# Kernel optimization log

Hardware: AMD Instinct MI355X
Metric: run time of the kernel (lower is better)

## Reference

```python
"""Hybrid bidirectional encoder layer (Hymba-style parallel head groups), one shared weight set applied to two request groups.

Per layer (sandwich RMSNorm + adaLN shift/scale/gate from a per-sequence conditioning vector c):
  x <- x + 1/2 * gate1 * RMSNorm_post(SwiGLU_1(mod(RMSNorm_pre(x))))
  x <- x + gate2 * RMSNorm_post(W_out [PoolMixer(z_pool) | BiRWKV7(z_rwkv)]),  z = mod(RMSNorm_pre(x)) @ W_in
  x <- x + 1/2 * gate3 * RMSNorm_post(SwiGLU_2(mod(RMSNorm_pre(x))))
Inputs: x_prompt (BATCH, SEQ, D_MODEL), x_sample (DEC_BATCH, DEC_SEQ, D_MODEL),
        c_prompt (BATCH, D_MODEL), c_sample (DEC_BATCH, D_MODEL), weights with leading DEPTH axis.
Outputs: (y_prompt (BATCH, SEQ, D_MODEL), y_sample (DEC_BATCH, DEC_SEQ, D_MODEL)).
"""
import jax, jax.numpy as jnp
from jax import lax

D_MODEL = 1024
BATCH = 8
SEQ = 4096
DEPTH = 1
DEC_BATCH = 8
DEC_SEQ = 8192

D_POOL = D_MODEL // 2
D_RWKV = D_MODEL - D_POOL
POOL_WINDOWS = (2, 4, 8, 16)
N_POOL_GROUPS = len(POOL_WINDOWS)
POOL_GROUP = D_POOL // N_POOL_GROUPS
HEAD_DIM = 64
N_HEADS = D_RWKV // HEAD_DIM
R_DECAY = 64
R_AAA = 64
R_GATE = 160
N_DIR = 2
D_FF = 2816
P_RWKV = 3 * D_RWKV + N_DIR * R_DECAY + N_DIR * R_AAA + R_GATE
P_IN = D_POOL + P_RWKV
N_MOD = 9
RMS_EPS = 1e-6
GN_EPS = 64e-5
L2_EPS = 1e-12


def rmsnorm(x, g):
    x32 = x.astype(jnp.float32)
    y = x32 * lax.rsqrt(jnp.mean(x32 * x32, axis=-1, keepdims=True) + RMS_EPS) * g.astype(jnp.float32)
    return y.astype(x.dtype)


def modulate(h, shift, scale):
    return h * (1 + scale) + shift


def swiglu(h, w1, w3, w2):
    return (jax.nn.silu(h @ w1) * (h @ w3)) @ w2


def token_shift(z, mu):
    prev = jnp.pad(z[:, :-1], ((0, 0), (1, 0), (0, 0)))
    nxt = jnp.pad(z[:, 1:], ((0, 0), (0, 1), (0, 0)))
    return z + (0.5 * (prev + nxt) - z) * mu


def pool_mixer(z, pool_w, pool_scale):
    B, T, _ = z.shape
    z = z.astype(jnp.float32)
    cs = jnp.concatenate([jnp.zeros((B, 1, D_POOL), jnp.float32), jnp.cumsum(z, axis=1)], axis=1)
    t = jnp.arange(T)
    outs = []
    for gi, win in enumerate(POOL_WINDOWS):
        sl = slice(gi * POOL_GROUP, (gi + 1) * POOL_GROUP)
        lo = jnp.clip(t - win // 2, 0, T)
        hi = jnp.clip(t + win // 2, 0, T)
        csg = cs[..., sl]
        wsum = jnp.take(csg, hi, axis=1) - jnp.take(csg, lo, axis=1)
        count = (hi - lo).astype(jnp.float32)[None, :, None]
        outs.append(wsum / count - z[..., sl])
    p = jnp.stack(outs, axis=2)
    p = jnp.einsum('btgc,gcd->btgd', p, pool_w.astype(jnp.float32))
    return p.reshape(B, T, D_POOL) * pool_scale.astype(jnp.float32)


def wkv_scan(r, decay, k, v, kk, a, reverse):
    B, T, H, N = r.shape
    xs = tuple(jnp.moveaxis(t_, 1, 0) for t_ in (r, decay, k, v, -kk, kk * a))

    def step(S, inp):
        r_t, w_t, k_t, v_t, na_t, b_t = inp
        sa = jnp.einsum('bhvk,bhk->bhv', S, na_t)
        S = S * w_t[:, :, None, :] + sa[..., None] * b_t[:, :, None, :] + v_t[..., None] * k_t[:, :, None, :]
        y = jnp.einsum('bhvk,bhk->bhv', S, r_t)
        return S, y

    S0 = jnp.zeros((B, H, N, N), jnp.float32)
    _, y = lax.scan(step, S0, xs, reverse=reverse)
    return jnp.moveaxis(y, 0, 1)


def rwkv7_mixer(z, w0, w2, a0, a2, g2, k_k, k_a, r_k, lnx_g, lnx_b):
    B, T, _ = z.shape
    f32 = jnp.float32
    z = z.astype(f32)
    hd = lambda t_: t_.reshape(t_.shape[:-1] + (N_HEADS, HEAD_DIM))
    r = hd(z[..., 0:D_RWKV])
    k = hd(z[..., D_RWKV:2 * D_RWKV])
    v = hd(z[..., 2 * D_RWKV:3 * D_RWKV])
    o = 3 * D_RWKV
    zw = (z[..., o:o + R_DECAY], z[..., o + R_DECAY:o + 2 * R_DECAY])
    o += 2 * R_DECAY
    za = (z[..., o:o + R_AAA], z[..., o + R_AAA:o + 2 * R_AAA])
    o += 2 * R_AAA
    zg = z[..., o:o + R_GATE]
    kkh = hd(k_k.astype(f32))
    kah = hd(k_a.astype(f32))
    rkh = hd(r_k.astype(f32))
    kk = k * kkh
    kk = kk / jnp.maximum(jnp.sqrt(jnp.sum(kk * kk, axis=-1, keepdims=True)), L2_EPS)
    ys = []
    bonus = []
    for d in range(N_DIR):
        w_log = -jax.nn.softplus(-(w0[d].astype(f32) + jnp.tanh(zw[d]) @ w2[d].astype(f32))) - 0.5
        decay = hd(jnp.exp(-jnp.exp(w_log)))
        a = hd(jax.nn.sigmoid(a0[d].astype(f32) + za[d] @ a2[d].astype(f32)))
        k_d = k * (1 + (a - 1) * kah)
        ys.append(wkv_scan(r, decay, k_d, v, kk, a, reverse=(d == 1)))
        bonus.append(jnp.sum(r * k_d * rkh, axis=-1, keepdims=True) * v)
    y = ys[0] + ys[1]
    mean = jnp.mean(y, axis=-1, keepdims=True)
    var = jnp.mean(jnp.square(y - mean), axis=-1, keepdims=True)
    y = (y - mean) * lax.rsqrt(var + GN_EPS) * hd(lnx_g.astype(f32)) + hd(lnx_b.astype(f32))
    g = jax.nn.sigmoid(zg) @ g2.astype(f32)
    return (y + bonus[0] + bonus[1]).reshape(B, T, D_RWKV) * g


def encoder_layer(x, c, ada_w, ada_b, n1_pre, n1_post, f1_w1, f1_w3, f1_w2,
                  nm_pre, nm_post, w_in, shift_mu, pool_w, pool_scale,
                  w0, w2, a0, a2, g2, k_k, k_a, r_k, lnx_g, lnx_b, w_out,
                  n2_pre, n2_post, f2_w1, f2_w3, f2_w2):
    B = x.shape[0]
    mod = (jax.nn.silu(c) @ ada_w + ada_b).reshape(B, N_MOD, D_MODEL)[:, :, None, :]
    h = modulate(rmsnorm(x, n1_pre), mod[:, 0], mod[:, 1])
    x = x + 0.5 * mod[:, 2] * rmsnorm(swiglu(h, f1_w1, f1_w3, f1_w2), n1_post)
    h = modulate(rmsnorm(x, nm_pre), mod[:, 3], mod[:, 4])
    z = h @ w_in
    zp = z[..., :D_POOL]
    zr = token_shift(z[..., D_POOL:], shift_mu)
    m = jnp.concatenate([pool_mixer(zp, pool_w, pool_scale),
                         rwkv7_mixer(zr, w0, w2, a0, a2, g2, k_k, k_a, r_k, lnx_g, lnx_b)], axis=-1)
    m = m.astype(x.dtype) @ w_out
    x = x + mod[:, 5] * rmsnorm(m, nm_post)
    h = modulate(rmsnorm(x, n2_pre), mod[:, 6], mod[:, 7])
    x = x + 0.5 * mod[:, 8] * rmsnorm(swiglu(h, f2_w1, f2_w3, f2_w2), n2_post)
    return x


def encoder_trunk(x, c, params):
    for i in range(DEPTH):
        x = encoder_layer(x, c, *[p[i] for p in params])
    return x


def setup_inputs(seed: int = 0) -> dict:
    key = jax.random.key(seed)
    ks = iter(jax.random.split(key, 48))
    f32 = jnp.float32
    nrm = lambda shape, scale: scale * jax.random.normal(next(ks), shape, f32)
    L, D, F = DEPTH, D_MODEL, D_FF
    return {
        "x_prompt": nrm((BATCH, SEQ, D), 1.0),
        "x_sample": nrm((DEC_BATCH, DEC_SEQ, D), 1.0),
        "c_prompt": nrm((BATCH, D), 1.0),
        "c_sample": nrm((DEC_BATCH, D), 1.0),
        "ada_w": nrm((L, D, N_MOD * D), 0.5 * D ** -0.5),
        "ada_b": nrm((L, N_MOD * D), 0.01),
        "n1_pre": 1.0 + nrm((L, D), 0.05),
        "n1_post": 1.0 + nrm((L, D), 0.05),
        "f1_w1": nrm((L, D, F), D ** -0.5),
        "f1_w3": nrm((L, D, F), D ** -0.5),
        "f1_w2": nrm((L, F, D), F ** -0.5),
        "nm_pre": 1.0 + nrm((L, D), 0.05),
        "nm_post": 1.0 + nrm((L, D), 0.05),
        "w_in": nrm((L, D, P_IN), D ** -0.5),
        "shift_mu": jax.random.uniform(next(ks), (L, P_RWKV), f32),
        "pool_w": nrm((L, N_POOL_GROUPS, POOL_GROUP, POOL_GROUP), POOL_GROUP ** -0.5),
        "pool_scale": 1.0 + nrm((L, D_POOL), 0.1),
        "w0": -1.0 + nrm((L, N_DIR, D_RWKV), 0.5),
        "w2": nrm((L, N_DIR, R_DECAY, D_RWKV), R_DECAY ** -0.5),
        "a0": nrm((L, N_DIR, D_RWKV), 0.5),
        "a2": nrm((L, N_DIR, R_AAA, D_RWKV), 0.5 * R_AAA ** -0.5),
        "g2": nrm((L, R_GATE, D_RWKV), R_GATE ** -0.5),
        "k_k": 0.85 + nrm((L, D_RWKV), 0.05),
        "k_a": 1.0 + nrm((L, D_RWKV), 0.05),
        "r_k": nrm((L, D_RWKV), 0.5),
        "lnx_g": 1.0 + nrm((L, D_RWKV), 0.05),
        "lnx_b": nrm((L, D_RWKV), 0.01),
        "w_out": nrm((L, D, D), D ** -0.5),
        "n2_pre": 1.0 + nrm((L, D), 0.05),
        "n2_post": 1.0 + nrm((L, D), 0.05),
        "f2_w1": nrm((L, D, F), D ** -0.5),
        "f2_w3": nrm((L, D, F), D ** -0.5),
        "f2_w2": nrm((L, F, D), F ** -0.5),
    }


def reference(x_prompt, x_sample, c_prompt, c_sample, ada_w, ada_b, n1_pre, n1_post, f1_w1, f1_w3, f1_w2,
              nm_pre, nm_post, w_in, shift_mu, pool_w, pool_scale,
              w0, w2, a0, a2, g2, k_k, k_a, r_k, lnx_g, lnx_b, w_out,
              n2_pre, n2_post, f2_w1, f2_w3, f2_w2):
    params = (ada_w, ada_b, n1_pre, n1_post, f1_w1, f1_w3, f1_w2,
              nm_pre, nm_post, w_in, shift_mu, pool_w, pool_scale,
              w0, w2, a0, a2, g2, k_k, k_a, r_k, lnx_g, lnx_b, w_out,
              n2_pre, n2_post, f2_w1, f2_w3, f2_w2)
    y_prompt = encoder_trunk(x_prompt, c_prompt, params)
    y_sample = encoder_trunk(x_sample, c_sample, params)
    return (y_prompt, y_sample)
```

## Files before the change

### kernel.hip

```cpp
#include <hip/hip_runtime.h>
#include <hip/hip_cooperative_groups.h>
#include <cstdio>
namespace cg = cooperative_groups;

#ifndef ONE_LAUNCH
#define ONE_LAUNCH 1
#endif

typedef unsigned short bf16_t;
typedef short bf16x8 __attribute__((ext_vector_type(8)));
typedef float f32x4 __attribute__((ext_vector_type(4)));
typedef float f32x2 __attribute__((ext_vector_type(2)));
#define LAS __attribute__((address_space(3)))

constexpr int D = 1024, FF = 2816, NTOK = 98304, NPROMPT = 32768, ZLD = 2560, PINW = 2464;
constexpr int NTHR = 512;
constexpr int SMEM_BYTES = 162048;

struct Params {
  const float *x_prompt, *x_sample, *c_prompt, *c_sample, *ada_w, *ada_b, *n1_pre, *n1_post, *f1_w1, *f1_w3, *f1_w2,
      *nm_pre, *nm_post, *w_in, *shift_mu, *pool_w, *pool_scale, *w0, *w2, *a0, *a2, *g2, *k_k, *k_a, *r_k, *lnx_g, *lnx_b,
      *w_out, *n2_pre, *n2_post, *f2_w1, *f2_w3, *f2_w2;
  float* out;
  char* ws;
};
#define PREF const __attribute__((address_space(4))) Params&
constexpr size_t al256(size_t b) { return (b + 255) & ~(size_t)255; }
constexpr size_t OFF_W13A = 0;
constexpr size_t OFF_W13B = OFF_W13A + al256((size_t)2 * FF * D * 2);
constexpr size_t OFF_W2A = OFF_W13B + al256((size_t)2 * FF * D * 2);
constexpr size_t OFF_W2B = OFF_W2A + al256((size_t)D * FF * 2);
constexpr size_t OFF_WINT = OFF_W2B + al256((size_t)D * FF * 2);
constexpr size_t OFF_WOUTT = OFF_WINT + al256((size_t)ZLD * D * 2);
constexpr size_t OFF_MOD = OFF_WOUTT + al256((size_t)D * D * 2);
constexpr size_t OFF_SBON = OFF_MOD + al256((size_t)16 * 9216 * 4);
constexpr size_t OFF_RH = OFF_SBON + al256((size_t)NTOK * 16 * 4);
constexpr size_t OFF_RY = OFF_RH + al256((size_t)NTOK * D * 2);
constexpr size_t OFF_RU = OFF_RY + al256((size_t)NTOK * D * 2);
constexpr size_t WS_NEED = OFF_RU + al256((size_t)NTOK * FF * 2);
#define P_W13A ((bf16_t*)(p.ws + OFF_W13A))
#define P_W13B ((bf16_t*)(p.ws + OFF_W13B))
#define P_W2A ((bf16_t*)(p.ws + OFF_W2A))
#define P_W2B ((bf16_t*)(p.ws + OFF_W2B))
#define P_WINT ((bf16_t*)(p.ws + OFF_WINT))
#define P_WOUTT ((bf16_t*)(p.ws + OFF_WOUTT))
#define P_MOD ((float*)(p.ws + OFF_MOD))
#define P_SBON ((float*)(p.ws + OFF_SBON))
#define P_RH ((bf16_t*)(p.ws + OFF_RH))
#define P_RY ((bf16_t*)(p.ws + OFF_RY))
#define P_RU ((bf16_t*)(p.ws + OFF_RU))

typedef __bf16 bf16x2_t __attribute__((ext_vector_type(2)));
__device__ __forceinline__ unsigned cvt_pk_bf16(float lo, float hi) {
  f32x2 v = {lo, hi};
  bf16x2_t b = __builtin_convertvector(v, bf16x2_t);
  return __builtin_bit_cast(unsigned, b);
}
__device__ __forceinline__ float bf_lo(unsigned u) { return __uint_as_float(u << 16); }
__device__ __forceinline__ float bf_hi(unsigned u) { return __uint_as_float(u & 0xffff0000u); }
__device__ __forceinline__ float bf2f(bf16_t b) { return __uint_as_float(((unsigned)b) << 16); }
__device__ __forceinline__ void unpack8(uint4 v, float* o) {
  o[0] = bf_lo(v.x); o[1] = bf_hi(v.x); o[2] = bf_lo(v.y); o[3] = bf_hi(v.y);
  o[4] = bf_lo(v.z); o[5] = bf_hi(v.z); o[6] = bf_lo(v.w); o[7] = bf_hi(v.w);
}
__device__ __forceinline__ uint4 pack8(const float* o) {
  uint4 v; v.x = cvt_pk_bf16(o[0], o[1]); v.y = cvt_pk_bf16(o[2], o[3]); v.z = cvt_pk_bf16(o[4], o[5]); v.w = cvt_pk_bf16(o[6], o[7]);
  return v;
}
__device__ __forceinline__ float sigmoidf_(float x) { return __builtin_amdgcn_rcpf(1.f + __expf(-x)); }
template <int CTRL> __device__ __forceinline__ float dpp_f(float x) {
  return __int_as_float(__builtin_amdgcn_update_dpp(0, __float_as_int(x), CTRL, 0xf, 0xf, false));
}
__device__ __forceinline__ float row16_sum(float x) {
  x += dpp_f<0x128>(x); x += dpp_f<0x124>(x); x += dpp_f<0x122>(x); x += dpp_f<0x121>(x);
  return x;
}
template <class T> __device__ __forceinline__ T sel(bool c, T a, T b) { return c ? a : b; }
__device__ __forceinline__ int opaque_tid_w(int wid) {
  int l;
  asm volatile("v_mbcnt_lo_u32_b32 %0, -1, 0\n\tv_mbcnt_hi_u32_b32 %0, -1, %0" : "=v"(l));
  return wid * 64 + l;
}
#define opaque_tid() opaque_tid_w(wid_u)
__device__ __forceinline__ float wave_sum(float v) {
  v = row16_sum(v);
  const float a = __int_as_float(__builtin_amdgcn_readlane(__float_as_int(v), 0)), b = __int_as_float(__builtin_amdgcn_readlane(__float_as_int(v), 16));
  const float c = __int_as_float(__builtin_amdgcn_readlane(__float_as_int(v), 32)), d = __int_as_float(__builtin_amdgcn_readlane(__float_as_int(v), 48));
  return (a + b) + (c + d);
}
__device__ __forceinline__ float quad_sum(float x) { x += dpp_f<0xB1>(x); x += dpp_f<0x4E>(x); return x; }
__device__ __forceinline__ int seq_start(int s) { return s < 8 ? s * 4096 : NPROMPT + (s - 8) * 8192; }
__device__ __forceinline__ void row_seq(int row, int& s, int& t, int& T) {
  if (row < NPROMPT) { s = row >> 12; t = row & 4095; T = 4096; }
  else { int r = row - NPROMPT; s = 8 + (r >> 13); t = r & 8191; T = 8192; }
}

__device__ __forceinline__ void tr_tile(const float* __restrict__ src, int ldsrc, int k0, int n0, int nvalid, bf16_t* __restrict__ dst, int ldd,
                        int kdst0, int mode, float* sm, const int tid) {
#pragma unroll
  for (int i = 0; i < 2; ++i) {
    const int r = (tid >> 4) + 32 * i, c = (tid & 15) * 4;
    float4 v = make_float4(0.f, 0.f, 0.f, 0.f);
    if (n0 + c < nvalid) v = *(const float4*)(src + (size_t)(k0 + r) * ldsrc + n0 + c);
    float* d = sm + r * 65 + c;
    d[0] = v.x; d[1] = v.y; d[2] = v.z; d[3] = v.w;
  }
  __syncthreads();
  {
    const int n = tid >> 3, kc = (tid & 7) * 8;
    float o[8];
#pragma unroll
    for (int j = 0; j < 8; ++j) o[j] = sm[(kc + j) * 65 + n];
    int nn = n0 + n, drow;
    if (mode == 0) drow = nn;
    else drow = 32 * (nn >> 4) + (nn & 15) + (mode == 2 ? 16 : 0);
    *(uint4*)(dst + (size_t)drow * ldd + kdst0 + k0 + kc) = pack8(o);
  }
  __syncthreads();
}

__device__ __forceinline__ void prep_phase(PREF p, char* smem, const int wid_u) {
  float* sm = (float*)smem;
  const int tid = opaque_tid();
  constexpr int N_MOD = 144, N_EFF = 128, N_W13 = 4 * 704, N_W2 = 2 * 704, N_WIN = 640, N_WOUT = 128;
  constexpr int TOTAL = N_MOD + N_EFF + N_W13 + N_W2 + N_WIN + N_WOUT;
  for (int item = blockIdx.x; item < TOTAL; item += gridDim.x) {
    int it = item;
    if (it < N_MOD) {
      const int j0 = it * 64;
      float* sc = sm;
      float* red = sm + 16384;
      for (int idx = tid; idx < 16384; idx += NTHR) {
        const int s = idx >> 10, k = idx & 1023;
        const float* cp_ = p.c_prompt; const float* cs_ = p.c_sample;
        const float c = s < 8 ? cp_[s * 1024 + k] : cs_[(s - 8) * 1024 + k];
        sc[idx] = c / (1.f + __expf(-c));
      }
      __syncthreads();
      const int col = tid & 63, kg = tid >> 6;
      float acc[16];
#pragma unroll
      for (int s = 0; s < 16; ++s) acc[s] = 0.f;
      for (int k = kg * 128; k < kg * 128 + 128; ++k) {
        const float w = p.ada_w[(size_t)k * 9216 + j0 + col];
#pragma unroll
        for (int s = 0; s < 16; ++s) acc[s] += sc[s * 1024 + k] * w;
      }
#pragma unroll
      for (int s = 0; s < 16; ++s) red[(kg * 16 + s) * 64 + col] = acc[s];
      __syncthreads();
      for (int o = tid; o < 1024; o += NTHR) {
        const int s = o >> 6, c2 = o & 63;
        float v = p.ada_b[j0 + c2];
#pragma unroll
        for (int g = 0; g < 8; ++g) v += red[(g * 16 + s) * 64 + c2];
        P_MOD[s * 9216 + j0 + c2] = v;
      }
      __syncthreads();
      continue;
    }
    it -= N_MOD;
    if (it < N_EFF) {
      const int g = it >> 5, itile = (it >> 4) & 1, ntile = it & 15;
      float* As = sm;
      float* Bs = sm + 64 * 129;
      for (int idx = tid; idx < 64 * 128; idx += NTHR) {
        const int i = idx >> 7, j = idx & 127;
        As[i * 129 + j] = p.pool_w[((size_t)g * 128 + itile * 64 + i) * 128 + j] * p.pool_scale[g * 128 + j];
      }
      for (int idx = tid; idx < 128 * 64; idx += NTHR) {
        const int j = idx >> 6, nn = idx & 63;
        Bs[j * 65 + nn] = p.w_out[(size_t)(g * 128 + j) * 1024 + ntile * 64 + nn];
      }
      __syncthreads();
      const int i = tid >> 3, nn0 = (tid & 7) * 8;
      float acc[8];
#pragma unroll
      for (int q = 0; q < 8; ++q) acc[q] = 0.f;
      for (int j = 0; j < 128; ++j) {
        const float a = As[i * 129 + j];
#pragma unroll
        for (int q = 0; q < 8; ++q) acc[q] += a * Bs[j * 65 + nn0 + q];
      }
#pragma unroll
      for (int q = 0; q < 8; ++q)
        P_WOUTT[(size_t)(ntile * 64 + nn0 + q) * 1024 + g * 128 + itile * 64 + i] = (bf16_t)(cvt_pk_bf16(acc[q], 0.f) & 0xffff);
      __syncthreads();
      continue;
    }
    it -= N_EFF;
    if (it < N_W13) {
      const int which = it / 704, r = it % 704;
      const int kt = r / 44, ntl = r % 44;
      const float* src = sel(which < 2, sel(which == 0, p.f1_w1, p.f1_w3), sel(which == 2, p.f2_w1, p.f2_w3));
      bf16_t* dst = sel(which < 2, P_W13A, P_W13B);
      tr_tile(src, FF, kt * 64, ntl * 64, FF, dst, D, 0, (which & 1) ? 2 : 1, sm, tid);
      continue;
    }
    it -= N_W13;
    if (it < N_W2) {
      const int which = it / 704, r = it % 704;
      const int kt = r / 16, ntl = r % 16;
      tr_tile(sel(which != 0, p.f2_w2, p.f1_w2), D, kt * 64, ntl * 64, D, sel(which != 0, P_W2B, P_W2A), FF, 0, 0, sm, tid);
      continue;
    }
    it -= N_W2;
    if (it < N_WIN) {
      const int kt = it / 40, ntl = it % 40;
      tr_tile(p.w_in, PINW, kt * 64, ntl * 64, PINW, P_WINT, D, 0, 0, sm, tid);
      continue;
    }
    it -= N_WIN;
    {
      const int kt = it / 16, ntl = it % 16;
      tr_tile(p.w_out + (size_t)512 * 1024, D, kt * 64, ntl * 64, D, P_WOUTT, D, 512, 0, sm, tid);
    }
  }
}

template <int MODE>
__device__ __forceinline__ void row_phase(const float* __restrict__ xp, const float* __restrict__ xs, float* __restrict__ xout,
                          const bf16_t* __restrict__ y, bf16_t* __restrict__ h, const float* __restrict__ mod,
                          const float* __restrict__ npost, const float* __restrict__ npre, int gate_idx, float cgate, int shift_idx, const int wid_u) {
  const int tid_ = opaque_tid();
  const int lane = tid_ & 63;
  const int gw = blockIdx.x * 8 + (tid_ >> 6), GW = gridDim.x * 8;
  for (int chunk = gw; chunk < NTOK / 16; chunk += GW) {
    const int row0 = chunk * 16;
    int s, t, T;
    row_seq(row0, s, t, T);
    const float* md = mod + s * 9216;
    f32x4 Am[4], Bm[4], Gm[4];
#pragma unroll
    for (int i = 0; i < 4; ++i) {
      const int c = i * 256 + lane * 4;
      if (MODE != 2) {
        f32x4 np = *(const f32x4*)(npre + c), sc = *(const f32x4*)(md + (shift_idx + 1) * 1024 + c);
        Am[i] = np * (sc + 1.f);
        Bm[i] = *(const f32x4*)(md + shift_idx * 1024 + c);
      }
      if (MODE != 0) {
        f32x4 g = *(const f32x4*)(md + gate_idx * 1024 + c), po = *(const f32x4*)(npost + c);
        Gm[i] = g * po * cgate;
      }
    }
    for (int r = 0; r < 16; ++r) {
      const int row = row0 + r;
      const float* xr = (row < NPROMPT) ? xp + (size_t)row * D : xs + (size_t)(row - NPROMPT) * D;
      f32x4 xv[4];
#pragma unroll
      for (int i = 0; i < 4; ++i) xv[i] = *(const f32x4*)(xr + i * 256 + lane * 4);
      if (MODE != 0) {
        f32x4 yv[4];
        float ss = 0.f;
#pragma unroll
        for (int i = 0; i < 4; ++i) {
          uint2 u = *(const uint2*)(y + (size_t)row * D + i * 256 + lane * 4);
          yv[i] = (f32x4){bf_lo(u.x), bf_hi(u.x), bf_lo(u.y), bf_hi(u.y)};
          ss += yv[i][0] * yv[i][0] + yv[i][1] * yv[i][1] + yv[i][2] * yv[i][2] + yv[i][3] * yv[i][3];
        }
        ss = wave_sum(ss);
        const float rs = rsqrtf(ss * (1.f / 1024.f) + 1e-6f);
#pragma unroll
        for (int i = 0; i < 4; ++i) {
          xv[i] = xv[i] + Gm[i] * yv[i] * rs;
          *(f32x4*)(xout + (size_t)row * D + i * 256 + lane * 4) = xv[i];
        }
      }
      if (MODE != 2) {
        float ss = 0.f;
#pragma unroll
        for (int i = 0; i < 4; ++i) ss += xv[i][0] * xv[i][0] + xv[i][1] * xv[i][1] + xv[i][2] * xv[i][2] + xv[i][3] * xv[i][3];
        ss = wave_sum(ss);
        const float rs = rsqrtf(ss * (1.f / 1024.f) + 1e-6f);
#pragma unroll
        for (int i = 0; i < 4; ++i) {
          f32x4 hv = xv[i] * rs * Am[i] + Bm[i];
          uint2 u; u.x = cvt_pk_bf16(hv[0], hv[1]); u.y = cvt_pk_bf16(hv[2], hv[3]);
          *(uint2*)(h + (size_t)row * D + i * 256 + lane * 4) = u;
        }
      }
    }
  }
}

constexpr int BM = 256, BK = 64, HALF = 128, NXCD = 8, WGM = 8, HT = HALF * BK;
__device__ __forceinline__ int lds_byte(int r, int c) {
  int st = (r >> 4) * 2 + (c >> 5), rr = r & 15, cc = c & 31, ob = rr * 64 + cc * 2;
  return st * 1024 + (ob ^ (((ob >> 9) & 1) << 5));
}
__device__ __forceinline__ void stage_rc(int b, int& R, int& C) {
  int st = b / 1024, sb = b % 1024, swz = sb ^ (((sb >> 9) & 1) << 5);
  R = (st >> 1) * 16 + swz / 64; C = (st & 1) * 32 + (swz % 64) / 2;
}

__device__ __forceinline__ void gemm_tile(const bf16_t* __restrict__ A, const bf16_t* __restrict__ Bt, bf16_t* __restrict__ C,
                                          int K, int ldc, int brow, int bcol, LAS bf16_t* shm, const int EPI, const int tid) {
#define SA(b, h) (shm + ((b) * 2 + (h)) * HT)
#define SB(b, h) (shm + (4 + (b) * 2 + (h)) * HT)
#define STAGE(P, BASE, br, kt) do { const char* _gb = (const char*)(BASE) + (((long)(br) * K + (long)(kt) * BK) << 1); \
    _Pragma("unroll") for (int _i = 0; _i < 2; ++_i) { \
      __builtin_amdgcn_global_load_lds((const unsigned*)(_gb + voff[_i]), \
        (LAS unsigned*)((LAS char*)(P) + ldsw + _i * 8192), 16, 0, 0); } } while (0)
#define LDA(dst, b, h) _Pragma("unroll") for (int m = 0; m < 4; ++m) _Pragma("unroll") for (int k = 0; k < 2; ++k) \
    dst[m][k] = *(const LAS bf16x8*)((LAS char*)SA(b, h) + aoff + m * 2048 + k * 1024)
#define LDB(dst, b, h) _Pragma("unroll") for (int n = 0; n < 2; ++n) _Pragma("unroll") for (int k = 0; k < 2; ++k) \
    dst[n][k] = *(const LAS bf16x8*)((LAS char*)SB(b, h) + boff + n * 2048 + k * 1024)
#define MMA(ai, bj, At_, Bt_) do { __builtin_amdgcn_s_setprio(1); \
    _Pragma("unroll") for (int m = 0; m < 4; ++m) _Pragma("unroll") for (int n = 0; n < 2; ++n) _Pragma("unroll") for (int k = 0; k < 2; ++k) \
      acc[ai][bj][m][n] = __builtin_amdgcn_mfma_f32_16x16x32_bf16(Bt_[n][k], At_[m][k], acc[ai][bj][m][n], 0, 0, 0); \
    __builtin_amdgcn_s_setprio(0); } while (0)
#define WAIT_V(n) asm volatile("s_waitcnt vmcnt(" #n ")" ::: "memory")
#define WAIT_L(n) asm volatile("s_waitcnt lgkmcnt(" #n ")" ::: "memory")
#define BAR __builtin_amdgcn_s_barrier()
#define SCHED __builtin_amdgcn_sched_barrier(0)
  const int wid = __builtin_amdgcn_readfirstlane(tid >> 6), lane = tid & 63, wr = wid >> 2, wc = wid & 3, fr = lane & 15, fq = lane >> 4;
  const int aoff = lds_byte(wr * 64 + fr, fq * 8), boff = lds_byte(wc * 32 + fr, fq * 8);
  f32x4 acc[2][2][4][2] = {};
  bf16x8 At[4][2], B0[2][2], B1[2][2];
  unsigned voff[2];
  const int ldsw = wid * 1024;
#pragma unroll
  for (int _i = 0; _i < 2; ++_i) { int _r, _c; stage_rc(tid * 16 + _i * 8192, _r, _c); voff[_i] = (unsigned)(_r * K + _c) * 2u; }
  const int nt = K / BK;
  STAGE(SB(0, 0), Bt, bcol, 0); STAGE(SA(0, 0), A, brow, 0);
  STAGE(SB(0, 1), Bt, bcol + HALF, 0); STAGE(SA(0, 1), A, brow + HALF, 0);
  if (wr == 1) BAR;
  WAIT_V(4); BAR;
  STAGE(SB(1, 0), Bt, bcol, 1); STAGE(SA(1, 0), A, brow, 1); STAGE(SB(1, 1), Bt, bcol + HALF, 1);
  WAIT_V(6); BAR;
  for (int t = 0; t < nt - 2; t += 2) {
    LDB(B0, 0, 0); SCHED; LDA(At, 0, 0); STAGE(SA(1, 1), A, brow + HALF, t + 1);
    WAIT_L(8); BAR; WAIT_L(0); MMA(0, 0, At, B0); BAR; SCHED;
    LDB(B1, 0, 1); STAGE(SB(0, 0), Bt, bcol, t + 2);
    BAR; WAIT_L(0); MMA(0, 1, At, B1); BAR;
    LDA(At, 0, 1); STAGE(SA(0, 0), A, brow, t + 2);
    BAR; WAIT_L(0); MMA(1, 0, At, B0); BAR; SCHED;
    STAGE(SB(0, 1), Bt, bcol + HALF, t + 2);
    WAIT_V(6); BAR; MMA(1, 1, At, B1); BAR;
    LDB(B0, 1, 0); SCHED; LDA(At, 1, 0); STAGE(SA(0, 1), A, brow + HALF, t + 2);
    WAIT_L(8); BAR; WAIT_L(0); MMA(0, 0, At, B0); BAR; SCHED;
    LDB(B1, 1, 1); STAGE(SB(1, 0), Bt, bcol, t + 3);
    BAR; WAIT_L(0); MMA(0, 1, At, B1); BAR;
    LDA(At, 1, 1); STAGE(SA(1, 0), A, brow, t + 3);
    BAR; WAIT_L(0); MMA(1, 0, At, B0); BAR; SCHED;
    STAGE(SB(1, 1), Bt, bcol + HALF, t + 3);
    WAIT_V(6); BAR; MMA(1, 1, At, B1); BAR;
  }
  { LDB(B0, 0, 0); LDA(At, 0, 0); STAGE(SA(1, 1), A, brow + HALF, nt - 1);
    BAR; WAIT_L(0); MMA(0, 0, At, B0); BAR;
    LDB(B1, 0, 1); BAR; WAIT_L(0); MMA(0, 1, At, B1); BAR;
    LDA(At, 0, 1); WAIT_V(4); BAR; WAIT_L(0); MMA(1, 0, At, B0); MMA(1, 1, At, B1); BAR; }
  { LDB(B0, 1, 0); LDA(At, 1, 0); WAIT_V(2); BAR; WAIT_L(0); MMA(0, 0, At, B0); BAR;
    LDB(B1, 1, 1); WAIT_V(0); BAR; WAIT_L(0); MMA(0, 1, At, B1); BAR;
    LDA(At, 1, 1); BAR; WAIT_L(0); MMA(1, 0, At, B0); MMA(1, 1, At, B1); BAR; }
  if (wr == 0) BAR;
#pragma unroll
  for (int ai = 0; ai < 2; ++ai)
#pragma unroll
    for (int m = 0; m < 4; ++m) {
      const size_t row = (size_t)(brow + ai * HALF + wr * 64 + m * 16 + fr);
#pragma unroll
      for (int bj = 0; bj < 2; ++bj) {
        if (EPI == 0) {
#pragma unroll
          for (int n = 0; n < 2; ++n) {
            const f32x4 v = acc[ai][bj][m][n];
            uint2 u; u.x = cvt_pk_bf16(v[0], v[1]); u.y = cvt_pk_bf16(v[2], v[3]);
            *(uint2*)(C + row * ldc + bcol + bj * HALF + wc * 32 + n * 16 + fq * 4) = u;
          }
        } else {
          const f32x4 a = acc[ai][bj][m][0], b = acc[ai][bj][m][1];
          float o[4];
#pragma unroll
          for (int j = 0; j < 4; ++j) o[j] = a[j] * __builtin_amdgcn_rcpf(1.f + __expf(-a[j])) * b[j];
          uint2 u; u.x = cvt_pk_bf16(o[0], o[1]); u.y = cvt_pk_bf16(o[2], o[3]);
          *(uint2*)(C + row * ldc + ((bcol + bj * HALF + wc * 32) >> 1) + fq * 4) = u;
        }
      }
    }
#undef SA
#undef SB
#undef STAGE
#undef LDA
#undef LDB
#undef MMA
}

__device__ __forceinline__ void gemm_phase(const bf16_t* A, const bf16_t* Bt, bf16_t* C, int M, int N, int K, int ldc, int EPI, char* smem, const int wid_u) {
  const int nM = M / BM, nN = N / BM, nwg = nM * nN;
  const int tid = opaque_tid();
  for (int L = blockIdx.x; L < nwg; L += gridDim.x) {
    int wgid = L;
    { int q = nwg / NXCD, r = nwg % NXCD, xcd = wgid % NXCD, off = wgid / NXCD;
      wgid = (xcd < r ? xcd * (q + 1) : r * (q + 1) + (xcd - r) * q) + off; }
    const int nig = WGM * nN, gid = wgid / nig, fm = gid * WGM, gsz = min(nM - fm, WGM);
    const int pm = fm + ((wgid % nig) % gsz), pn = (wgid % nig) / gsz;
    gemm_tile(A, Bt, C, K, ldc, pm * BM, pn * BM, (LAS bf16_t*)smem, EPI, tid);
  }
}

__device__ __forceinline__ void load_shift16(const bf16_t* __restrict__ z, int row, int t, int T, int col, const float* __restrict__ mu, float* o) {
  const bf16_t* pz = z + (size_t)row * ZLD + col;
  uint4 c0 = *(const uint4*)pz, c1 = *(const uint4*)(pz + 8);
  uint4 p0 = make_uint4(0, 0, 0, 0), p1 = p0, n0 = p0, n1 = p0;
  if (t > 0) { p0 = *(const uint4*)(pz - ZLD); p1 = *(const uint4*)(pz - ZLD + 8); }
  if (t < T - 1) { n0 = *(const uint4*)(pz + ZLD); n1 = *(const uint4*)(pz + ZLD + 8); }
  float c[16], pv[16], nx[16];
  unpack8(c0, c); unpack8(c1, c + 8); unpack8(p0, pv); unpack8(p1, pv + 8); unpack8(n0, nx); unpack8(n1, nx + 8);
#pragma unroll
  for (int q = 0; q < 16; ++q) o[q] = c[q] + (0.5f * (pv[q] + nx[q]) - c[q]) * mu[col - 512 + q];
}
__device__ __forceinline__ void load_shift8(const bf16_t* __restrict__ z, int row, int t, int T, int col, const float* __restrict__ mu, float* o) {
  const bf16_t* pz = z + (size_t)row * ZLD + col;
  uint4 c0 = *(const uint4*)pz;
  uint4 p0 = make_uint4(0, 0, 0, 0), n0 = p0;
  if (t > 0) p0 = *(const uint4*)(pz - ZLD);
  if (t < T - 1) n0 = *(const uint4*)(pz + ZLD);
  float c[8], pv[8], nx[8];
  unpack8(c0, c); unpack8(p0, pv); unpack8(n0, nx);
#pragma unroll
  for (int q = 0; q < 8; ++q) o[q] = c[q] + (0.5f * (pv[q] + nx[q]) - c[q]) * mu[col - 512 + q];
}

constexpr int TC = 32;
constexpr int SV = TC * 64;
__device__ __forceinline__ void pool_tile(const bf16_t* __restrict__ z, bf16_t* __restrict__ mo, int tile, int tid) {
  const int row0 = tile * 32;
  int s, t0, T;
  row_seq(row0, s, t0, T);
  for (int idx = tid; idx < 32 * 64; idx += NTHR) {
    const int tok = idx >> 6, oc = idx & 63, row = row0 + tok, t = t0 + tok;
    const int c0 = oc * 8, half = 1 << (c0 >> 7);
    const int lo = max(t - half, 0), hi = min(t + half, T);
    float sum[8];
#pragma unroll
    for (int q = 0; q < 8; ++q) sum[q] = 0.f;
    float zc[8];
    for (int tt = lo; tt < hi; ++tt) {
      float zz[8];
      unpack8(*(const uint4*)(z + (size_t)(row + tt - t) * ZLD + c0), zz);
#pragma unroll
      for (int q = 0; q < 8; ++q) sum[q] += zz[q];
      if (tt == t) {
#pragma unroll
        for (int q = 0; q < 8; ++q) zc[q] = zz[q];
      }
    }
    const float ic = 1.f / (float)(hi - lo);
#pragma unroll
    for (int q = 0; q < 8; ++q) sum[q] = sum[q] * ic - zc[q];
    *(uint4*)(mo + (size_t)row * D + c0) = pack8(sum);
  }
}

struct Raw16 { uint4 c0, c1, p0, p1, n0, n1; };
__device__ __forceinline__ void load_raw16(Raw16& r, const bf16_t* __restrict__ z, int row, int t, int T, int col) {
  const bf16_t* pz = z + (size_t)row * ZLD + col;
  r.c0 = *(const uint4*)pz; r.c1 = *(const uint4*)(pz + 8);
  r.p0 = make_uint4(0, 0, 0, 0); r.p1 = r.p0; r.n0 = r.p0; r.n1 = r.p0;
  if (t > 0) { r.p0 = *(const uint4*)(pz - ZLD); r.p1 = *(const uint4*)(pz - ZLD + 8); }
  if (t < T - 1) { r.n0 = *(const uint4*)(pz + ZLD); r.n1 = *(const uint4*)(pz + ZLD + 8); }
}
__device__ __forceinline__ void shift16(const Raw16& r, const float* mu, float* o) {
  float c[16], pv[16], nx[16];
  unpack8(r.c0, c); unpack8(r.c1, c + 8); unpack8(r.p0, pv); unpack8(r.p1, pv + 8); unpack8(r.n0, nx); unpack8(r.n1, nx + 8);
#pragma unroll
  for (int q = 0; q < 16; ++q) o[q] = c[q] + (0.5f * (pv[q] + nx[q]) - c[q]) * mu[q];
}
__device__ __forceinline__ bf16x8 ldfrag(const bf16_t* base, int stride, int row0, int k0, int fr, int fq) {
  return *reinterpret_cast<const bf16x8*>(base + (row0 + fr) * stride + k0 + fq * 8);
}
__device__ __forceinline__ uint2 pack4(f32x4 v) { uint2 u; u.x = cvt_pk_bf16(v[0], v[1]); u.y = cvt_pk_bf16(v[2], v[3]); return u; }
#define MFMA16(a, b, c) __builtin_amdgcn_mfma_f32_16x16x32_bf16(a, b, c, 0, 0, 0)

constexpr int CS_NAB = 0, CS_NAK = 4096, CS_NBRT = 8192, CS_NKRT = 10752, CS_QT = 13312, CS_W = 15872, CS_Z = 20992, CS_GT = 26112,
              CS_RYT = 35328, CS_VN = 39936;
constexpr int CS_AT = 49152, CS_RT = CS_AT + 4608, CS_BT = CS_RT + 4608, CS_KT = CS_BT + 4608, CS_BB = 67584, CS_KB = CS_BB + 5120,
              CS_VT = CS_KB + 5120, CS_ATT = 82944, CS_PL = 92160, CS_SBF = 92416, CS_PRIV = 110848, CS_CST = 143616, CS_BL = 145664;

__device__ __forceinline__ void lds_barrier() {
  asm volatile("s_waitcnt lgkmcnt(0)" ::: "memory");
  __builtin_amdgcn_s_barrier();
  asm volatile("" ::: "memory");
}
template <int Q> __device__ __forceinline__ float quad_bcast(float x) { return dpp_f<Q * 0x55>(x); }

template <int S0> __device__ __forceinline__ void solve_steps(float (&x)[8], const float* nab, int seg) {
  if constexpr (S0 < 32) {
    const float xs = quad_bcast<(S0 >> 3)>(x[S0 & 7]);
    const f32x4 n0 = *(const f32x4*)(nab + S0 * 32 + seg * 8), n1 = *(const f32x4*)(nab + S0 * 32 + seg * 8 + 4);
    x[0] += xs * n0[0]; x[1] += xs * n0[1]; x[2] += xs * n0[2]; x[3] += xs * n0[3];
    x[4] += xs * n1[0]; x[5] += xs * n1[1]; x[6] += xs * n1[2]; x[7] += xs * n1[3];
    solve_steps<S0 + 1>(x, nab, seg);
  }
}

__device__ __forceinline__ void scan_phase(PREF p, char* smem, const int wid_u) {
  float* stepbuf = (float*)smem;
  float* Nab = (float*)(smem + CS_NAB);
  bf16_t* NakT = (bf16_t*)(smem + CS_NAK);
  bf16_t* VNb = (bf16_t*)(smem + CS_VN);
  bf16_t* NbrT = (bf16_t*)(smem + CS_NBRT);
  bf16_t* NkrT = (bf16_t*)(smem + CS_NKRT);
  bf16_t* TT = (bf16_t*)(smem + CS_QT);
  bf16_t* Wb = (bf16_t*)(smem + CS_W);
  bf16_t* Zb = (bf16_t*)(smem + CS_Z);
  bf16_t* GT = (bf16_t*)(smem + CS_GT);
  bf16_t* RyT = (bf16_t*)(smem + CS_RYT);
  bf16_t* At = (bf16_t*)(smem + CS_AT);
  bf16_t* Rt = (bf16_t*)(smem + CS_RT);
  bf16_t* Bt = (bf16_t*)(smem + CS_BT);
  bf16_t* Kt = (bf16_t*)(smem + CS_KT);
  bf16_t* Bb = (bf16_t*)(smem + CS_BB);
  bf16_t* Kb = (bf16_t*)(smem + CS_KB);
  bf16_t* VT = (bf16_t*)(smem + CS_VT);
  bf16_t* AtTb = (bf16_t*)(smem + CS_ATT);
  float* PLs = (float*)(smem + CS_PL);
  bf16_t* Sbf = (bf16_t*)(smem + CS_SBF);
  float* cst = (float*)(smem + CS_CST);
  const bf16_t* z = P_RU;
  const int tid = opaque_tid();
  const int wave = __builtin_amdgcn_readfirstlane(tid >> 6), lane = tid & 63, fr = lane & 15, fq = lane >> 4;
  const int item = blockIdx.x;
  if (item < 256) {
    const int s = item < 128 ? 8 + (item >> 4) : ((item - 128) >> 4);
    const int h = (item & 15) >> 1, d = item & 1;
    const int T = s < 8 ? 4096 : 8192, r0seq = seq_start(s), nch = T / 32;
    bf16_t* yout = P_RY + (size_t)d * NTOK * 512;
    {
      const int g = tid >> 6, k = tid & 63;
      float v;
      if (g == 0) v = p.shift_mu[2048 - 512 + d * 64 + k];
      else if (g == 1) v = p.shift_mu[2176 - 512 + d * 64 + k];
      else if (g == 2) v = p.shift_mu[1024 - 512 + h * 64 + k];
      else if (g == 3) v = p.shift_mu[512 - 512 + h * 64 + k];
      else if (g == 4) v = p.shift_mu[1536 - 512 + h * 64 + k];
      else if (g == 5) v = p.k_k[h * 64 + k];
      else if (g == 6) v = p.k_a[h * 64 + k];
      else v = p.r_k[h * 64 + k];
      cst[g * 64 + k] = v;
      for (int i = tid; i < 2 * 64 * 72 / 2; i += NTHR) ((unsigned*)Sbf)[i] = 0u;
    }
    const int role = wave >> 1, th = wave & 1;
    const int tl = lane >> 2, cq = lane & 3;
    bf16_t* Ab = (bf16_t*)(smem + CS_PRIV + (wave & 3) * 8192);
    float* tmpa = (float*)(smem + CS_PRIV + (wave & 3) * 8192 + 2560);
    uint4* Blds = (uint4*)(smem + CS_BL) + (role & 1) * 512;
    float bias[4] = {0.f, 0.f, 0.f, 0.f};
    if (role < 2) {
      const float* lsrc = sel(role != 0, p.a2, p.w2) + (size_t)d * 64 * 512 + h * 64;
      if (th == 0) {
#pragma unroll
        for (int nt = 0; nt < 4; ++nt)
#pragma unroll
          for (int ks = 0; ks < 2; ++ks) {
            float o[8];
#pragma unroll
            for (int q = 0; q < 8; ++q) o[q] = lsrc[(size_t)(ks * 32 + fq * 8 + q) * 512 + nt * 16 + fr];
            Blds[(nt * 2 + ks) * 64 + lane] = pack8(o);
          }
      }
#pragma unroll
      for (int nt = 0; nt < 4; ++nt) bias[nt] = sel(role != 0, p.a0, p.w0)[d * 512 + h * 64 + nt * 16 + fr];
    }
    const int colA = (role == 0 ? 2048 + d * 64 : role == 1 ? 2176 + d * 64 : 512 + h * 64) + cq * 16;
    const int colB = (role == 1 ? 1024 : 1536) + h * 64 + cq * 16;
    Raw16 ra, rb;
    {
      const int j = th * 16 + tl, t = d ? T - 1 - j : j, row = r0seq + t;
      if (role < 3) load_raw16(ra, z, row, t, T, colA);
      if (role == 1 || role == 2) load_raw16(rb, z, row, t, T, colB);
    }
    f32x4 Sa = {0.f, 0.f, 0.f, 0.f}, Sb = Sa;
    uint2 y_def = make_uint2(0u, 0u);
    float sb_def = 0.f;
    const int mt = wave >> 1, hn = wave & 1, nt0 = 2 * hn, nt1 = 2 * hn + 1;
    __syncthreads();

    for (int c = 0; c < nch; ++c) {
      if (role < 3) {
        const int j = th * 16 + tl;
        const int istep = c * 32 + j;
        const int t = d ? T - 1 - istep : istep;
        const int row = r0seq + t;
        float v16[16];
        if (role < 2) {
          shift16(ra, cst + role * 64 + cq * 16, v16);
          if (role == 0) {
#pragma unroll
            for (int q = 0; q < 16; ++q) { const float e = __expf(2.f * v16[q]); v16[q] = 1.f - 2.f * __builtin_amdgcn_rcpf(e + 1.f); }
          }
          *(uint4*)(Ab + tl * 72 + cq * 16) = pack8(v16);
          *(uint4*)(Ab + tl * 72 + cq * 16 + 8) = pack8(v16 + 8);
          __builtin_amdgcn_wave_barrier();
          f32x4 acc[4] = {};
#pragma unroll
          for (int ks = 0; ks < 2; ++ks) {
            const bf16x8 a = *reinterpret_cast<const bf16x8*>(Ab + fr * 72 + ks * 32 + fq * 8);
#pragma unroll
            for (int nt = 0; nt < 4; ++nt) { const uint4 bu = Blds[(nt * 2 + ks) * 64 + lane]; acc[nt] = MFMA16(a, *reinterpret_cast<const bf16x8*>(&bu), acc[nt]); }
          }
          if (role == 0) {
#pragma unroll
            for (int nt = 0; nt < 4; ++nt)
#pragma unroll
              for (int jj = 0; jj < 4; ++jj) {
                const float sg = sigmoidf_(bias[nt] + acc[nt][jj]);
                stepbuf[0 * SV + (th * 16 + fq * 4 + jj) * 64 + nt * 16 + fr] = __expf(-0.6065306597126334f * sg);
              }
            __builtin_amdgcn_wave_barrier();
            {
              float wl[16];
#pragma unroll
              for (int i = 0; i < 16; ++i) wl[i] = stepbuf[0 * SV + (th * 16 + i) * 64 + lane];
              float pr = 1.f;
#pragma unroll
              for (int i = 0; i < 16; ++i) { pr *= wl[i]; stepbuf[0 * SV + (th * 16 + i) * 64 + lane] = pr; }
            }
          } else {
#pragma unroll
            for (int nt = 0; nt < 4; ++nt)
#pragma unroll
              for (int jj = 0; jj < 4; ++jj) tmpa[(fq * 4 + jj) * 68 + nt * 16 + fr] = sigmoidf_(bias[nt] + acc[nt][jj]);
            __builtin_amdgcn_wave_barrier();
            float av[16], kd[16];
#pragma unroll
            for (int q = 0; q < 4; ++q) { f32x4 a4 = *(const f32x4*)(tmpa + tl * 68 + cq * 16 + q * 4); av[q * 4] = a4[0]; av[q * 4 + 1] = a4[1]; av[q * 4 + 2] = a4[2]; av[q * 4 + 3] = a4[3]; }
            shift16(rb, cst + 2 * 64 + cq * 16, v16);
            float kk[16], ss = 0.f;
#pragma unroll
            for (int q = 0; q < 16; ++q) { kk[q] = v16[q] * cst[5 * 64 + cq * 16 + q]; ss += kk[q] * kk[q]; }
            ss = quad_sum(ss);
            const float inv = 1.f / fmaxf(sqrtf(ss), 1e-12f);
#pragma unroll
            for (int q = 0; q < 16; ++q) { kk[q] *= inv; kd[q] = v16[q] * (1.f + (av[q] - 1.f) * cst[6 * 64 + cq * 16 + q]); }
#pragma unroll
            for (int q = 0; q < 4; ++q) {
              *(f32x4*)(stepbuf + 3 * SV + j * 64 + cq * 16 + q * 4) = (f32x4){-kk[q * 4], -kk[q * 4 + 1], -kk[q * 4 + 2], -kk[q * 4 + 3]};
              *(f32x4*)(stepbuf + 4 * SV + j * 64 + cq * 16 + q * 4) = (f32x4){kk[q * 4] * av[q * 4], kk[q * 4 + 1] * av[q * 4 + 1], kk[q * 4 + 2] * av[q * 4 + 2], kk[q * 4 + 3] * av[q * 4 + 3]};
              *(f32x4*)(stepbuf + 1 * SV + j * 64 + cq * 16 + q * 4) = (f32x4){kd[q * 4], kd[q * 4 + 1], kd[q * 4 + 2], kd[q * 4 + 3]};
            }
          }
        } else {
          shift16(ra, cst + 3 * 64 + cq * 16, v16);
#pragma unroll
          for (int q = 0; q < 4; ++q) *(f32x4*)(stepbuf + 2 * SV + j * 64 + cq * 16 + q * 4) = (f32x4){v16[q * 4], v16[q * 4 + 1], v16[q * 4 + 2], v16[q * 4 + 3]};
          shift16(rb, cst + 4 * 64 + cq * 16, v16);
#pragma unroll
          for (int q = 0; q < 4; ++q) *(f32x4*)(stepbuf + 5 * SV + j * 64 + cq * 16 + q * 4) = (f32x4){v16[q * 4], v16[q * 4 + 1], v16[q * 4 + 2], v16[q * 4 + 3]};
        }
      }
      if (c > 0) {
        const int ip = (c - 1) * 32 + hn * 16 + fr, tp = d ? T - 1 - ip : ip;
        *(uint2*)(yout + (size_t)(r0seq + tp) * 512 + h * 64 + mt * 16 + fq * 4) = y_def;
        if (role == 2 && cq == 0) { const int is_ = (c - 1) * 32 + th * 16 + tl, tg = d ? T - 1 - is_ : is_; P_SBON[((size_t)(r0seq + tg) * 8 + h) * 2 + d] = sb_def; }
      }
      if (role < 3 && c + 1 < nch) {
        const int is2 = (c + 1) * 32 + th * 16 + tl;
        const int t2 = d ? T - 1 - is2 : is2;
        const int row2 = r0seq + t2;
        load_raw16(ra, z, row2, t2, T, colA);
        if (role >= 1) load_raw16(rb, z, row2, t2, T, colB);
      }
      lds_barrier();
      {
        const int k = lane, seg = wave;
        const float* sw = stepbuf + 0 * SV + k;
        const float P15 = sw[15 * 64];
        const float hiF = seg >= 4 ? P15 : 1.f;
        float P[5];
        P[0] = seg == 0 ? 1.f : sw[(4 * seg - 1) * 64] * (seg > 4 ? P15 : 1.f);
#pragma unroll
        for (int i = 0; i < 4; ++i) P[i + 1] = sw[(4 * seg + i) * 64] * hiF;
        const float PL = sw[31 * 64] * P15;
        if (role == 2) {
          const int j = th * 16 + tl;
          float bs = 0.f;
#pragma unroll
          for (int q = 0; q < 16; ++q) bs += stepbuf[2 * SV + j * 64 + cq * 16 + q] * stepbuf[1 * SV + j * 64 + cq * 16 + q] * cst[7 * 64 + cq * 16 + q];
          bs = quad_sum(bs);
          sb_def = bs;
        }
        f32x4 bb, kb, at, vv;
#pragma unroll
        for (int i = 0; i < 4; ++i) {
          const int t = 4 * seg + i;
          const float inv = __builtin_amdgcn_rcpf(P[i + 1]);
          const float a_ = P[i] * stepbuf[3 * SV + t * 64 + k];
          const float rraw = stepbuf[2 * SV + t * 64 + k], kraw = stepbuf[1 * SV + t * 64 + k];
          const float r_ = P[i + 1] * rraw;
          const float b_ = stepbuf[4 * SV + t * 64 + k] * inv;
          const float k_ = kraw * inv;

          At[t * 72 + k] = (bf16_t)(cvt_pk_bf16(a_, 0.f) & 0xffff);
          Rt[t * 72 + k] = (bf16_t)(cvt_pk_bf16(r_, 0.f) & 0xffff);
          Bt[t * 72 + k] = (bf16_t)(cvt_pk_bf16(b_, 0.f) & 0xffff);
          Kt[t * 72 + k] = (bf16_t)(cvt_pk_bf16(k_, 0.f) & 0xffff);
          bb[i] = b_ * PL; kb[i] = k_ * PL; at[i] = a_;
          vv[i] = stepbuf[5 * SV + t * 64 + k];
        }
        *(uint2*)(Bb + k * 40 + 4 * seg) = pack4(bb);
// ... 285 lines not shown
```

Measured before the change: 6.830 ms.

## Make GEMM phase persistent, prefetching the next tile's K-slices across tile boundaries

Merges gemm_tile into a persistent gemm_phase loop. At the end of each tile's K-loop, the last stages prefetch the first K-slices of the next assigned tile, so the pipeline no longer drains and refills between tiles. The epilogue runs while those loads are in flight. This removes the per-tile prologue and tail bubbles, at the cost of more complex addressing and the risk of LDS hazards, since the next tile's stages write buffers while the epilogue runs.

```diff
diff --git a/kernel.hip b/kernel.hip
--- a/kernel.hip
+++ b/kernel.hip
@@ -294,11 +294,25 @@
   R = (st >> 1) * 16 + swz / 64; C = (st & 1) * 32 + (swz % 64) / 2;
 }
 
-__device__ __forceinline__ void gemm_tile(const bf16_t* __restrict__ A, const bf16_t* __restrict__ Bt, bf16_t* __restrict__ C,
-                                          int K, int ldc, int brow, int bcol, LAS bf16_t* shm, const int EPI, const int tid) {
+__device__ __forceinline__ bool gemm_unit(int i, int nM, int nN, int nwg, int& pm, int& pn) {
+  const long L = (long)i * gridDim.x + blockIdx.x;
+  if (L >= nwg) return false;
+  int wgid = (int)L;
+  { int q = nwg / NXCD, r = nwg % NXCD, xcd = wgid % NXCD, off = wgid / NXCD;
+    wgid = (xcd < r ? xcd * (q + 1) : r * (q + 1) + (xcd - r) * q) + off; }
+  const int nig = WGM * nN, gid = wgid / nig, fm = gid * WGM, gsz = min(nM - fm, WGM);
+  pm = fm + ((wgid % nig) % gsz); pn = (wgid % nig) / gsz;
+  return true;
+}
+
+__device__ __forceinline__ void gemm_phase(const bf16_t* __restrict__ A, const bf16_t* __restrict__ Bt, bf16_t* __restrict__ C, int M, int N, int K,
+                                           int ldc, const int EPI, char* smem, const int wid_u) {
+  const int nM = M / BM, nN = N / BM, nwg = nM * nN;
+  const int tid = opaque_tid();
+  LAS bf16_t* shm = (LAS bf16_t*)smem;
 #define SA(b, h) (shm + ((b) * 2 + (h)) * HT)
 #define SB(b, h) (shm + (4 + (b) * 2 + (h)) * HT)
-#define STAGE(P, BASE, br, kt) do { const char* _gb = (const char*)(BASE) + (((long)(br) * K + (long)(kt) * BK) << 1); \
+#define STG(P, GB) do { const char* _gb = (GB); \
     _Pragma("unroll") for (int _i = 0; _i < 2; ++_i) { \
       __builtin_amdgcn_global_load_lds((const unsigned*)(_gb + voff[_i]), \
         (LAS unsigned*)((LAS char*)(P) + ldsw + _i * 8192), 16, 0, 0); } } while (0)
@@ -316,88 +330,106 @@
 #define SCHED __builtin_amdgcn_sched_barrier(0)
   const int wid = __builtin_amdgcn_readfirstlane(tid >> 6), lane = tid & 63, wr = wid >> 2, wc = wid & 3, fr = lane & 15, fq = lane >> 4;
   const int aoff = lds_byte(wr * 64 + fr, fq * 8), boff = lds_byte(wc * 32 + fr, fq * 8);
-  f32x4 acc[2][2][4][2] = {};
-  bf16x8 At[4][2], B0[2][2], B1[2][2];
   unsigned voff[2];
   const int ldsw = wid * 1024;
 #pragma unroll
   for (int _i = 0; _i < 2; ++_i) { int _r, _c; stage_rc(tid * 16 + _i * 8192, _r, _c); voff[_i] = (unsigned)(_r * K + _c) * 2u; }
   const int nt = K / BK;
-  STAGE(SB(0, 0), Bt, bcol, 0); STAGE(SA(0, 0), A, brow, 0);
-  STAGE(SB(0, 1), Bt, bcol + HALF, 0); STAGE(SA(0, 1), A, brow + HALF, 0);
+  const size_t kstep = (size_t)BK * 2, hstep = (size_t)HALF * K * 2, tstep = 2 * hstep;
+  int pm, pn, npm = 0, npn = 0, ui = 0;
+  if (!gemm_unit(0, nM, nN, nwg, pm, pn)) return;
+  f32x4 acc[2][2][4][2];
+#pragma unroll
+  for (int a = 0; a < 2; ++a)
+#pragma unroll
+    for (int b = 0; b < 2; ++b)
+#pragma unroll
+      for (int m = 0; m < 4; ++m)
+#pragma unroll
+        for (int n = 0; n < 2; ++n) acc[a][b][m][n] = (f32x4){0.f, 0.f, 0.f, 0.f};
+  bf16x8 At[4][2], B0[2][2], B1[2][2];
+  const char* cA = (const char*)A + (size_t)pm * tstep;
+  const char* cB = (const char*)Bt + (size_t)pn * tstep;
+  STG(SB(0, 0), cB); STG(SA(0, 0), cA); STG(SB(0, 1), cB + hstep); STG(SA(0, 1), cA + hstep);
   if (wr == 1) BAR;
   WAIT_V(4); BAR;
-  STAGE(SB(1, 0), Bt, bcol, 1); STAGE(SA(1, 0), A, brow, 1); STAGE(SB(1, 1), Bt, bcol + HALF, 1);
+  STG(SB(1, 0), cB + kstep); STG(SA(1, 0), cA + kstep); STG(SB(1, 1), cB + hstep + kstep);
   WAIT_V(6); BAR;
-  for (int t = 0; t < nt - 2; t += 2) {
-    LDB(B0, 0, 0); SCHED; LDA(At, 0, 0); STAGE(SA(1, 1), A, brow + HALF, t + 1);
-    WAIT_L(8); BAR; WAIT_L(0); MMA(0, 0, At, B0); BAR; SCHED;
-    LDB(B1, 0, 1); STAGE(SB(0, 0), Bt, bcol, t + 2);
-    BAR; WAIT_L(0); MMA(0, 1, At, B1); BAR;
-    LDA(At, 0, 1); STAGE(SA(0, 0), A, brow, t + 2);
-    BAR; WAIT_L(0); MMA(1, 0, At, B0); BAR; SCHED;
-    STAGE(SB(0, 1), Bt, bcol + HALF, t + 2);
-    WAIT_V(6); BAR; MMA(1, 1, At, B1); BAR;
-    LDB(B0, 1, 0); SCHED; LDA(At, 1, 0); STAGE(SA(0, 1), A, brow + HALF, t + 2);
-    WAIT_L(8); BAR; WAIT_L(0); MMA(0, 0, At, B0); BAR; SCHED;
-    LDB(B1, 1, 1); STAGE(SB(1, 0), Bt, bcol, t + 3);
-    BAR; WAIT_L(0); MMA(0, 1, At, B1); BAR;
-    LDA(At, 1, 1); STAGE(SA(1, 0), A, brow, t + 3);
-    BAR; WAIT_L(0); MMA(1, 0, At, B0); BAR; SCHED;
-    STAGE(SB(1, 1), Bt, bcol + HALF, t + 3);
-    WAIT_V(6); BAR; MMA(1, 1, At, B1); BAR;
-  }
-  { LDB(B0, 0, 0); LDA(At, 0, 0); STAGE(SA(1, 1), A, brow + HALF, nt - 1);
-    BAR; WAIT_L(0); MMA(0, 0, At, B0); BAR;
-    LDB(B1, 0, 1); BAR; WAIT_L(0); MMA(0, 1, At, B1); BAR;
-    LDA(At, 0, 1); WAIT_V(4); BAR; WAIT_L(0); MMA(1, 0, At, B0); MMA(1, 1, At, B1); BAR; }
-  { LDB(B0, 1, 0); LDA(At, 1, 0); WAIT_V(2); BAR; WAIT_L(0); MMA(0, 0, At, B0); BAR;
-    LDB(B1, 1, 1); WAIT_V(0); BAR; WAIT_L(0); MMA(0, 1, At, B1); BAR;
-    LDA(At, 1, 1); BAR; WAIT_L(0); MMA(1, 0, At, B0); MMA(1, 1, At, B1); BAR; }
+  for (;;) {
+    const bool has_next = gemm_unit(ui + 1, nM, nN, nwg, npm, npn);
+    const char* nA = has_next ? (const char*)A + (size_t)npm * tstep : cA;
+    const char* nB = has_next ? (const char*)Bt + (size_t)npn * tstep : cB;
+    for (int t = 0; t < nt; t += 2) {
+      const bool last = (t == nt - 2);
+      const char* a1 = cA + (size_t)(t + 1) * kstep;
+      const char* a2 = last ? nA : cA + (size_t)(t + 2) * kstep;
+      const char* b2 = last ? nB : cB + (size_t)(t + 2) * kstep;
+      const char* a3 = a2 + kstep;
+      const char* b3 = b2 + kstep;
+      LDB(B0, 0, 0); SCHED; LDA(At, 0, 0); STG(SA(1, 1), a1 + hstep);
+      WAIT_L(8); BAR; WAIT_L(0); MMA(0, 0, At, B0); BAR; SCHED;
+      LDB(B1, 0, 1); STG(SB(0, 0), b2);
+      BAR; WAIT_L(0); MMA(0, 1, At, B1); BAR;
+      LDA(At, 0, 1); STG(SA(0, 0), a2);
+      BAR; WAIT_L(0); MMA(1, 0, At, B0); BAR; SCHED;
+      STG(SB(0, 1), b2 + hstep);
+      WAIT_V(6); BAR; MMA(1, 1, At, B1); BAR;
+      LDB(B0, 1, 0); SCHED; LDA(At, 1, 0); STG(SA(0, 1), a2 + hstep);
+      WAIT_L(8); BAR; WAIT_L(0); MMA(0, 0, At, B0); BAR; SCHED;
+      LDB(B1, 1, 1); STG(SB(1, 0), b3);
+      BAR; WAIT_L(0); MMA(0, 1, At, B1); BAR;
+      LDA(At, 1, 1); STG(SA(1, 0), a3);
+      BAR; WAIT_L(0); MMA(1, 0, At, B0); BAR; SCHED;
+      STG(SB(1, 1), b3 + hstep);
+      WAIT_V(6); BAR; MMA(1, 1, At, B1); BAR;
+    }
+    {
+      const int brow = pm * BM, bcol = pn * BM;
+#pragma unroll
+      for (int ai = 0; ai < 2; ++ai)
+#pragma unroll
+        for (int m = 0; m < 4; ++m) {
+          const size_t row = (size_t)(brow + ai * HALF + wr * 64 + m * 16 + fr);
+#pragma unroll
+          for (int bj = 0; bj < 2; ++bj) {
+            if (EPI == 0) {
+#pragma unroll
+              for (int n = 0; n < 2; ++n) {
+                const f32x4 v = acc[ai][bj][m][n];
+                uint2 u; u.x = cvt_pk_bf16(v[0], v[1]); u.y = cvt_pk_bf16(v[2], v[3]);
+                *(uint2*)(C + row * ldc + bcol + bj * HALF + wc * 32 + n * 16 + fq * 4) = u;
+              }
+            } else {
+              const f32x4 a = acc[ai][bj][m][0], b = acc[ai][bj][m][1];
+              float o[4];
+#pragma unroll
+              for (int j = 0; j < 4; ++j) o[j] = a[j] * __builtin_amdgcn_rcpf(1.f + __expf(-a[j])) * b[j];
+              uint2 u; u.x = cvt_pk_bf16(o[0], o[1]); u.y = cvt_pk_bf16(o[2], o[3]);
+              *(uint2*)(C + row * ldc + ((bcol + bj * HALF + wc * 32) >> 1) + fq * 4) = u;
+            }
+          }
+        }
+    }
+    if (!has_next) break;
+#pragma unroll
+    for (int a = 0; a < 2; ++a)
+#pragma unroll
+      for (int b = 0; b < 2; ++b)
+#pragma unroll
+        for (int m = 0; m < 4; ++m)
+#pragma unroll
+          for (int n = 0; n < 2; ++n) acc[a][b][m][n] = (f32x4){0.f, 0.f, 0.f, 0.f};
+    pm = npm; pn = npn; cA = nA; cB = nB; ++ui;
+  }
+  WAIT_V(0);
   if (wr == 0) BAR;
-#pragma unroll
-  for (int ai = 0; ai < 2; ++ai)
-#pragma unroll
-    for (int m = 0; m < 4; ++m) {
-      const size_t row = (size_t)(brow + ai * HALF + wr * 64 + m * 16 + fr);
-#pragma unroll
-      for (int bj = 0; bj < 2; ++bj) {
-        if (EPI == 0) {
-#pragma unroll
-          for (int n = 0; n < 2; ++n) {
-            const f32x4 v = acc[ai][bj][m][n];
-            uint2 u; u.x = cvt_pk_bf16(v[0], v[1]); u.y = cvt_pk_bf16(v[2], v[3]);
-            *(uint2*)(C + row * ldc + bcol + bj * HALF + wc * 32 + n * 16 + fq * 4) = u;
-          }
-        } else {
-          const f32x4 a = acc[ai][bj][m][0], b = acc[ai][bj][m][1];
-          float o[4];
-#pragma unroll
-          for (int j = 0; j < 4; ++j) o[j] = a[j] * __builtin_amdgcn_rcpf(1.f + __expf(-a[j])) * b[j];
-          uint2 u; u.x = cvt_pk_bf16(o[0], o[1]); u.y = cvt_pk_bf16(o[2], o[3]);
-          *(uint2*)(C + row * ldc + ((bcol + bj * HALF + wc * 32) >> 1) + fq * 4) = u;
-        }
-      }
-    }
+  BAR;
 #undef SA
 #undef SB
-#undef STAGE
+#undef STG
 #undef LDA
 #undef LDB
 #undef MMA
-}
-
-__device__ __forceinline__ void gemm_phase(const bf16_t* A, const bf16_t* Bt, bf16_t* C, int M, int N, int K, int ldc, int EPI, char* smem, const int wid_u) {
-  const int nM = M / BM, nN = N / BM, nwg = nM * nN;
-  const int tid = opaque_tid();
-  for (int L = blockIdx.x; L < nwg; L += gridDim.x) {
-    int wgid = L;
-    { int q = nwg / NXCD, r = nwg % NXCD, xcd = wgid % NXCD, off = wgid / NXCD;
-      wgid = (xcd < r ? xcd * (q + 1) : r * (q + 1) + (xcd - r) * q) + off; }
-    const int nig = WGM * nN, gid = wgid / nig, fm = gid * WGM, gsz = min(nM - fm, WGM);
-    const int pm = fm + ((wgid % nig) % gsz), pn = (wgid % nig) / gsz;
-    gemm_tile(A, Bt, C, K, ldc, pm * BM, pn * BM, (LAS bf16_t*)smem, EPI, tid);
-  }
 }
 
 __device__ __forceinline__ void load_shift16(const bf16_t* __restrict__ z, int row, int t, int T, int col, const float* __restrict__ mu, float* o) {
```

New measurement: 6.741 ms. No clear change (-1.3%).
